# Optimization experiments

Measured on AMD Instinct MI355X. Metric: run time of the kernel, lower is better.

## Reference

```python
"""Hybrid diffusion / flow-matching backbone block: DEPTH layers of a shared trunk over [context prefix | latent tokens].

Inputs:  x (BATCH, SEQ, D_MODEL) noisy latent tokens on a GRID_W-wide latent grid,
         c (BATCH, D_MODEL) conditioning vector, ctx (BATCH, CTX_LEN, D_MODEL) context tokens,
         c_ctx (D_MODEL,) learned modulation vector for context tokens, plus per-layer weights (leading DEPTH axis).
Output:  latent stream (BATCH, SEQ, D_MODEL).
Each layer: sandwich-normed adaLN mixer sub-layer = parallel branches {multi-head latent attention, multi-scale pooling}
merged by per-channel sigmoid gates and one output projection; then a sandwich-normed adaLN SwiGLU FFN.
"""
import jax, jax.numpy as jnp
from jax import lax

D_MODEL = 1024
BATCH = 4
SEQ = 4096
DEPTH = 2

GRID_W = 64
CTX_LEN = 256
N_HEADS = 8
QK_NOPE = 128
QK_ROPE = 64
V_DIM = 128
Q_LORA = 256
KV_LORA = 128
POOL_W = 512
POOL_WINDOWS = (2, 4, 8, 16)
N_POOL_GROUPS = 4
POOL_GROUP = POOL_W // N_POOL_GROUPS
D_FF = -(-8 * D_MODEL // (3 * 256)) * 256
N_BRANCH = 2
N_MOD = 6
ROPE_THETA = 10000.0
ROPE_AXIS = QK_ROPE // 2
EPS = 1e-6
Q_BLOCK = 128
ATTN_SCALE = (QK_NOPE + QK_ROPE) ** -0.5

OFF_KV = Q_LORA
OFF_KR = OFF_KV + KV_LORA
OFF_POOL = OFF_KR + QK_ROPE
OFF_GATE = OFF_POOL + POOL_W
D_IN = OFF_GATE + N_BRANCH * D_MODEL


def rms_norm(x, g):
    x32 = x.astype(jnp.float32)
    y = x32 * lax.rsqrt(jnp.mean(x32 * x32, axis=-1, keepdims=True) + EPS)
    return (y * g.astype(jnp.float32)).astype(x.dtype)


def modulate(h, shift, scale):
    return h * (1.0 + scale) + shift


def axial_angles(n_tokens):
    rows = n_tokens // GRID_W
    row = jnp.repeat(jnp.arange(rows), GRID_W)
    col = jnp.tile(jnp.arange(GRID_W), rows)
    pos = jnp.stack([row, col], axis=-1).astype(jnp.float32)
    inv_freq = ROPE_THETA ** (-jnp.arange(0, ROPE_AXIS, 2, dtype=jnp.float32) / ROPE_AXIS)
    return pos[:, :, None] * inv_freq


def apply_rope_2d(x, ang):
    shp = x.shape
    xr = x.astype(jnp.float32).reshape(shp[:-1] + (2, 2, QK_ROPE // 4))
    x1, x2 = xr[..., 0, :], xr[..., 1, :]
    cos, sin = jnp.cos(ang), jnp.sin(ang)
    out = jnp.stack([x1 * cos - x2 * sin, x1 * sin + x2 * cos], axis=-2)
    return out.reshape(shp).astype(x.dtype)


def mla_queries(z_q, q_norm, w_uq):
    q = rms_norm(z_q, q_norm) @ w_uq
    q = q.reshape(q.shape[:-1] + (N_HEADS, QK_NOPE + QK_ROPE))
    return q[..., :QK_NOPE], q[..., QK_NOPE:]


def mla_keys_values(z_kv, kv_norm, w_ukv):
    kv = rms_norm(z_kv, kv_norm) @ w_ukv
    kv = kv.reshape(kv.shape[:-1] + (N_HEADS, QK_NOPE + V_DIM))
    return kv[..., :QK_NOPE], kv[..., QK_NOPE:]


def attend(q_nope, q_rope, k_nope, k_rope, v):
    s = jnp.einsum('bqhd,bkhd->bhqk', q_nope, k_nope) + jnp.einsum('bqhr,bkr->bhqk', q_rope, k_rope)
    p = jax.nn.softmax(s.astype(jnp.float32) * ATTN_SCALE, axis=-1).astype(v.dtype)
    return jnp.einsum('bhqk,bkhd->bqhd', p, v)


def attend_blocked(q_nope, q_rope, k_nope, k_rope, v):
    b, t = q_nope.shape[:2]
    nb = t // Q_BLOCK
    qn = q_nope.reshape(b, nb, Q_BLOCK, N_HEADS, QK_NOPE).swapaxes(0, 1)
    qr = q_rope.reshape(b, nb, Q_BLOCK, N_HEADS, QK_ROPE).swapaxes(0, 1)
    o = lax.map(lambda qs: attend(qs[0], qs[1], k_nope, k_rope, v), (qn, qr))
    return o.swapaxes(0, 1).reshape(b, t, N_HEADS, V_DIM)


def multiscale_pool(u, w_pool, pool_scale, w_o_pool):
    b, t = u.shape[:2]
    cs = jnp.pad(jnp.cumsum(u.astype(jnp.float32), axis=1), ((0, 0), (1, 0), (0, 0)))
    pos = jnp.arange(t)
    groups = []
    for g, w in enumerate(POOL_WINDOWS):
        lo = jnp.clip(pos - w // 2, 0, t)
        hi = jnp.clip(pos + (w - w // 2), 0, t)
        sl = slice(g * POOL_GROUP, (g + 1) * POOL_GROUP)
        csg = cs[:, :, sl]
        mean = (csg[:, hi] - csg[:, lo]) / (hi - lo).astype(jnp.float32)[None, :, None]
        groups.append(mean.astype(u.dtype) - u[:, :, sl])
    d = jnp.stack(groups, axis=2)
    y = jnp.einsum('btgc,gce->btge', d, w_pool).reshape(b, t, POOL_W) * pool_scale
    return y @ w_o_pool


def mix_branches(z, o_att, w_o_mla, w_pool, pool_scale, w_o_pool, w_out):
    b, t = z.shape[:2]
    o_pool = multiscale_pool(z[..., OFF_POOL:OFF_GATE], w_pool, pool_scale, w_o_pool)
    gates = jax.nn.sigmoid(z[..., OFF_GATE:]).reshape(b, t, N_BRANCH, D_MODEL)
    merged = gates[:, :, 0] * (o_att.reshape(b, t, N_HEADS * V_DIM) @ w_o_mla) + gates[:, :, 1] * o_pool
    return merged @ w_out


def swiglu(h, w_gate, w_up, w_down):
    return (jax.nn.silu(h @ w_gate) * (h @ w_up)) @ w_down


def setup_inputs(seed: int = 0) -> dict:
    key = jax.random.key(seed)
    ks = jax.random.split(key, 24)
    f32 = jnp.float32

    def nrm(k, shape, fan_in):
        return jax.random.normal(k, shape, f32) * fan_in ** -0.5

    def gain(k, shape):
        return 1.0 + 0.05 * jax.random.normal(k, shape, f32)

    return {
        'x': jax.random.normal(ks[0], (BATCH, SEQ, D_MODEL), f32),
        'c': jax.random.normal(ks[1], (BATCH, D_MODEL), f32),
        'ctx': jax.random.normal(ks[2], (BATCH, CTX_LEN, D_MODEL), f32),
        'c_ctx': jax.random.normal(ks[3], (D_MODEL,), f32),
        'w_ada': nrm(ks[4], (DEPTH, D_MODEL, N_MOD * D_MODEL), D_MODEL),
        'b_ada': 0.01 * jax.random.normal(ks[5], (DEPTH, N_MOD * D_MODEL), f32),
        'g_pre_mix': gain(ks[6], (DEPTH, D_MODEL)),
        'w_in': nrm(ks[7], (DEPTH, D_MODEL, D_IN), D_MODEL),
        'q_norm': gain(ks[8], (DEPTH, Q_LORA)),
        'w_uq': nrm(ks[9], (DEPTH, Q_LORA, N_HEADS * (QK_NOPE + QK_ROPE)), Q_LORA),
        'kv_norm': gain(ks[10], (DEPTH, KV_LORA)),
        'w_ukv': nrm(ks[11], (DEPTH, KV_LORA, N_HEADS * (QK_NOPE + V_DIM)), KV_LORA),
        'w_o_mla': nrm(ks[12], (DEPTH, N_HEADS * V_DIM, D_MODEL), N_HEADS * V_DIM),
        'w_pool': nrm(ks[13], (DEPTH, N_POOL_GROUPS, POOL_GROUP, POOL_GROUP), POOL_GROUP),
        'pool_scale': 1.0 + 0.1 * jax.random.normal(ks[14], (DEPTH, POOL_W), f32),
        'w_o_pool': nrm(ks[15], (DEPTH, POOL_W, D_MODEL), POOL_W),
        'w_out': nrm(ks[16], (DEPTH, D_MODEL, D_MODEL), D_MODEL),
        'g_post_mix': gain(ks[17], (DEPTH, D_MODEL)),
        'g_pre_ffn': gain(ks[18], (DEPTH, D_MODEL)),
        'w_ffn_gate': nrm(ks[19], (DEPTH, D_MODEL, D_FF), D_MODEL),
        'w_ffn_up': nrm(ks[20], (DEPTH, D_MODEL, D_FF), D_MODEL),
        'w_ffn_down': nrm(ks[21], (DEPTH, D_FF, D_MODEL), D_FF),
        'g_post_ffn': gain(ks[22], (DEPTH, D_MODEL)),
    }


def reference(x, c, ctx, c_ctx, w_ada, b_ada, g_pre_mix, w_in, q_norm, w_uq, kv_norm, w_ukv, w_o_mla,
              w_pool, pool_scale, w_o_pool, w_out, g_post_mix, g_pre_ffn, w_ffn_gate, w_ffn_up, w_ffn_down,
              g_post_ffn):
    b, t, _ = x.shape
    ang = axial_angles(t).astype(x.dtype)
    xc = ctx
    for l in range(DEPTH):
        last = l == DEPTH - 1
        mod_x = (jax.nn.silu(c) @ w_ada[l] + b_ada[l]).reshape(b, 1, N_MOD, D_MODEL)
        mod_c = (jax.nn.silu(c_ctx) @ w_ada[l] + b_ada[l]).reshape(1, 1, N_MOD, D_MODEL)

        h = modulate(rms_norm(x, g_pre_mix[l]), mod_x[:, :, 1], mod_x[:, :, 0])
        hc = modulate(rms_norm(xc, g_pre_mix[l]), mod_c[:, :, 1], mod_c[:, :, 0])
        z = h @ w_in[l]
        if last:
            zc_kv = hc @ w_in[l][:, OFF_KV:OFF_POOL]
        else:
            zc = hc @ w_in[l]
            zc_kv = zc[..., OFF_KV:OFF_POOL]
        kc_nope, vc = mla_keys_values(zc_kv[..., :KV_LORA], kv_norm[l], w_ukv[l])
        kc_rope = zc_kv[..., KV_LORA:]
        q_nope, q_rope = mla_queries(z[..., :OFF_KV], q_norm[l], w_uq[l])
        q_rope = apply_rope_2d(q_rope, ang[:, None])
        k_nope, v = mla_keys_values(z[..., OFF_KV:OFF_KR], kv_norm[l], w_ukv[l])
        k_rope = apply_rope_2d(z[..., OFF_KR:OFF_POOL], ang)
        o = attend_blocked(q_nope, q_rope,
                           jnp.concatenate([kc_nope, k_nope], axis=1),
                           jnp.concatenate([kc_rope, k_rope], axis=1),
                           jnp.concatenate([vc, v], axis=1))
        y = mix_branches(z, o, w_o_mla[l], w_pool[l], pool_scale[l], w_o_pool[l], w_out[l])
        x = x + mod_x[:, :, 2] * rms_norm(y, g_post_mix[l])
        if not last:
            qc_nope, qc_rope = mla_queries(zc[..., :OFF_KV], q_norm[l], w_uq[l])
            oc = attend(qc_nope, qc_rope, kc_nope, kc_rope, vc)
            yc = mix_branches(zc, oc, w_o_mla[l], w_pool[l], pool_scale[l], w_o_pool[l], w_out[l])
            xc = xc + mod_c[:, :, 2] * rms_norm(yc, g_post_mix[l])

        hf = modulate(rms_norm(x, g_pre_ffn[l]), mod_x[:, :, 4], mod_x[:, :, 3])
        x = x + mod_x[:, :, 5] * rms_norm(swiglu(hf, w_ffn_gate[l], w_ffn_up[l], w_ffn_down[l]), g_post_ffn[l])
        if not last:
            hfc = modulate(rms_norm(xc, g_pre_ffn[l]), mod_c[:, :, 4], mod_c[:, :, 3])
            xc = xc + mod_c[:, :, 5] * rms_norm(swiglu(hfc, w_ffn_gate[l], w_ffn_up[l], w_ffn_down[l]), g_post_ffn[l])
    return x
```

## Files before the change

kernel.hip:

```cpp
#include <hip/hip_runtime.h>
#include <hip/hip_cooperative_groups.h>
#include <cstdio>
#include <cstdint>
namespace cg = cooperative_groups;

#ifndef USE_MFMA_GEMM
#define USE_MFMA_GEMM 1
#endif
#ifndef GEMM_MASK
#define GEMM_MASK 0xff
#endif
#define GEMM_ON(k) ((GEMM_MASK >> (k)) & 1)
#ifndef PROBE_DUP
#define PROBE_DUP 0
#endif
#define DUP(k) ((PROBE_DUP >> (k)) & 1)
#ifndef ATTN_ABL
#define ATTN_ABL 0
#endif
#ifndef GEMM_ALIGN
#define GEMM_ALIGN true
#endif
#ifndef GEMM_SP2
#define GEMM_SP2 true
#endif
#ifndef USE_ATTN2
#define USE_ATTN2 1
#endif
#ifndef NATIVE_PV
#define NATIVE_PV 1
#endif
#ifndef ATTN2_DMA
#define ATTN2_DMA 1
#endif
#ifndef ATTN2_MSEG
#define ATTN2_MSEG 1
#endif
#ifndef XS_BF16
#define XS_BF16 1
#endif
#ifndef SM_NEGM
#define SM_NEGM 1
#endif
#ifndef POOL2
#define POOL2 1
#endif
#ifndef ATTN2_PM
#define ATTN2_PM 0
#endif
#ifndef ATTN2_PV
#define ATTN2_PV 0
#endif
#ifndef ATTN2_GSEL
#define ATTN2_GSEL 0
#endif
#ifndef USE_CG_FIRST
#define USE_CG_FIRST 2
#endif
#ifndef USE_MFMA_ATTN
#define USE_MFMA_ATTN 1
#endif

constexpr int DM = 1024, NB = 4, SEQ = 4096, DEPTH = 2, CTX = 256, NH = 8;
constexpr int QL = 256, KVL = 128, ROPE = 64, PW = 512, DFF = 2816, DIN = 3008, NMOD = 6;
constexpr int OFF_KV = 256, OFF_KR = 384, OFF_POOL = 448, OFF_GATE = 960;
constexpr int NCTX = NB * CTX;
constexpr int MROWS = NCTX + NB * SEQ;
constexpr int ZAW = 960, QW = NH * 192, KW = 192, NIN = 3072, NGU = 2 * DFF;
constexpr int KPB = CTX + SEQ;
constexpr float EPS = 1e-6f;
constexpr float C2 = 0.07216878364870322f * 1.4426950408889634f;
constexpr int NTHREADS = 512, NWAVES = 8;
constexpr int LZY0 = (MROWS / 256) * (DM / 256) - 256;
constexpr int LDS_BYTES = 147456;

typedef unsigned short bf16_t;
typedef short bf16x8 __attribute__((ext_vector_type(8)));
typedef float f32x4 __attribute__((ext_vector_type(4)));
typedef float f32x2 __attribute__((ext_vector_type(2)));
typedef float f32x16 __attribute__((ext_vector_type(16)));
typedef unsigned u32x4 __attribute__((ext_vector_type(4)));
typedef unsigned u32x2 __attribute__((ext_vector_type(2)));

constexpr size_t MiB = 1u << 20;
constexpr size_t WS_CTL = 0;
constexpr size_t WS_MOD = 1 * MiB;
constexpr size_t WS_TAB = WS_MOD + 256 * 1024;
constexpr size_t WS_RSTDQ = WS_TAB + 16 * 1024;
constexpr size_t WS_XC = 2 * MiB;
constexpr size_t WS_W = 6 * MiB;
constexpr size_t W_IN = 0, W_Q = W_IN + (size_t)NIN * DM, W_O = W_Q + (size_t)QW * QL, W_PC = W_O + (size_t)DM * DM, W_OUT = W_PC + (size_t)DM * PW,
                 W_GU = W_OUT + (size_t)DM * DM, W_DN = W_GU + (size_t)NGU * DM, W_END = W_DN + (size_t)DM * DFF;
constexpr size_t LW_BYTES = W_END * 2;
constexpr size_t WS_AR = WS_W + 2 * LW_BYTES + (MiB - (2 * LW_BYTES) % MiB) % MiB;
constexpr size_t AR_G0 = WS_AR, AR_Y = AR_G0, AR_F = AR_G0;
constexpr size_t AR_G1 = WS_AR + 34 * MiB, AR_HF = AR_G1;
constexpr size_t AR_Q = WS_AR + 68 * MiB, AR_H = AR_Q, AR_MG = AR_Q, AR_ACT = AR_Q;
constexpr size_t AR_ZA = WS_AR + 119 * MiB, AR_O = AR_ZA;
constexpr size_t AR_D = WS_AR + 151 * MiB;
constexpr size_t AR_KL = WS_AR + 168 * MiB;
constexpr size_t WS_SLZ = WS_AR + 175 * MiB;
constexpr size_t AR_SLD = AR_G1;
constexpr int NSD = DFF / 256;
constexpr size_t WS_END = WS_SLZ + 4 * MiB;
static_assert(WS_END <= 256 * MiB, "workspace map exceeds 256 MiB");
static_assert((size_t)MROWS * ZAW * 2 <= 32 * MiB && (size_t)MROWS * DFF * 2 <= 100 * MiB - 6 * MiB, "arena");

__device__ __forceinline__ unsigned cvt_pk_bf16(float lo, float hi) { unsigned r; asm volatile("v_cvt_pk_bf16_f32 %0, %1, %2" : "=v"(r) : "v"(lo), "v"(hi)); return r; }
__device__ __forceinline__ float bf2f(unsigned short u) { return __uint_as_float((unsigned)u << 16); }
__device__ __forceinline__ float bflo(unsigned u) { return __uint_as_float(u << 16); }
__device__ __forceinline__ float bfhi(unsigned u) { return __uint_as_float(u & 0xffff0000u); }
__device__ __forceinline__ float wave_sum(float v) {
#pragma unroll
    for (int o = 1; o < 64; o <<= 1) v += __shfl_xor(v, o);
    return v;
}
__device__ __forceinline__ float sigmoidf_(float x) { return __builtin_amdgcn_rcpf(1.f + __builtin_amdgcn_exp2f(x * -1.4426950408889634f)); }

#ifndef USE_WT_STORES
#define USE_WT_STORES 1
#endif
__device__ __forceinline__ void st16(void* p, u32x4 v) {
#if USE_WT_STORES
    asm volatile("global_store_dwordx4 %0, %1, off sc1\n\ts_nop 1" :: "v"((__attribute__((address_space(1))) void*)p), "v"(v) : "memory");
#else
    *(u32x4*)p = v;
#endif
}
struct Args { const float* in[23]; float* out; unsigned char* ws; int ph_lo, ph_hi; };
typedef const __attribute__((address_space(4))) Args* KArgs;
__device__ __forceinline__ KArgs kargs() { KArgs p = (KArgs)__builtin_amdgcn_kernarg_segment_ptr(); asm volatile("" : "+s"(p)); return p; }
typedef __attribute__((address_space(1))) unsigned char* gws_t;
typedef __attribute__((address_space(1))) float* gout_t;
struct Ctx {
    gout_t out; gws_t ws;
    int tid, lane, wave, G, bid;
    __device__ __forceinline__ const float* in(int i) const { return kargs()->in[i]; }
};
__device__ __forceinline__ float* xs_row(const Ctx& C, int r) { return r < NCTX ? (float*)(C.ws + WS_XC) + (size_t)r * DM : (float*)(C.out + (size_t)(r - NCTX) * DM); }
__device__ __forceinline__ const float* xin_row(const Ctx& C, int r) { return r < NCTX ? C.in(2) + (size_t)r * DM : C.in(0) + (size_t)(r - NCTX) * DM; }
__device__ __forceinline__ int mod_slot(int r) { return r < NCTX ? 4 : (r - NCTX) / SEQ; }
__device__ __forceinline__ int key_index(int r) { return r < NCTX ? (r / CTX) * KPB + (r % CTX) : ((r - NCTX) / SEQ) * KPB + CTX + (r - NCTX) % SEQ; }

constexpr int BM = 256, NXCD = 8, WGM = 8;
struct Unit { int pm, pn, koff, ks; };
template <int LDA, int LDB, int KK> struct Gemm { const bf16_t* A; const bf16_t* Bt; static constexpr int lda = LDA, ldb = LDB, K = KK; };
struct StaticOrder {
    int nM, nN, nwg, G, c, pm0;
    __device__ void init(int nM_, int nN_, int G_, int c_, int pm0_ = 0) { nM = nM_; nN = nN_; nwg = nM * nN; G = G_; c = c_; pm0 = pm0_; }
    __device__ bool next(int i, Unit& u) const {
        const long L = (long)i * G + c; if (L >= nwg) return false;
        int wgid = (int)L; { const int q = nwg / NXCD, r = nwg % NXCD, xcd = wgid % NXCD, off = wgid / NXCD; wgid = (xcd < r ? xcd * (q + 1) : r * (q + 1) + (xcd - r) * q) + off; }
        const int nig = WGM * nN, gid = wgid / nig, fm = gid * WGM, gsz = (nM - fm) < WGM ? (nM - fm) : WGM;
        u.pm = pm0 + fm + ((wgid % nig) % gsz); u.pn = (wgid % nig) / gsz; u.koff = 0; u.ks = 0; return true;
    }
    __device__ __forceinline__ void a_ready(const Unit&) const {}
// ... 711 lines not shown
  for (int r = 0; r < 16; r += 2) { const float ra = __builtin_amdgcn_rcpf(li_l[crow(r, hi)]), rb = __builtin_amdgcn_rcpf(li_l[crow(r + 1, hi)]);
#pragma unroll
    for (int d0 = 0; d0 < 4; ++d0) { const float a = o[d0][r] * ra, b = o[d0][r + 1] * rb;
      const float recv = __shfl_xor(odd ? a : b, 1);
      const unsigned w = odd ? cvt_pk_bf16(recv, b) : cvt_pk_bf16(a, recv);
      const int orow = crow(odd ? r + 1 : r, hi);
      *(unsigned*)(Ow + (size_t)orow * DM + d0 * 32 + (r32 & ~1)) = w; } }
#undef STAGE_LOAD
#undef STAGE_WRITE
#undef RESC
#undef QKT
#if ATTN2_DMA
#undef DMA_K
#undef DMA_V
#undef VM0
#endif
}
#undef SBAR
}

template <class Src>
__device__ __forceinline__ void transpose_item(bf16_t* WT, int K, int item, int nblk, float* scr, int lane, const Src& src, const bool NTS = false) {
    const int kb = item / nblk, nb = item % nblk, k0 = 64 * kb, n0 = 32 * nb;
    float tv[32];
#pragma unroll
    for (int i = 0; i < 32; ++i) tv[i] = src(k0 + 2 * i + (lane >> 5), n0 + (lane & 31));
#pragma unroll
    for (int i = 0; i < 32; ++i) { const int kk = 2 * i + (lane >> 5); scr[kk * 33 + (lane & 31)] = tv[i]; }
    asm volatile("s_waitcnt lgkmcnt(0)" ::: "memory");
    const int c = lane & 7;
#pragma unroll
    for (int j = 0; j < 4; ++j) { const int n = (lane >> 3) + 8 * j; const float* s = scr + (8 * c) * 33 + n;
        u32x4 o; o.x = cvt_pk_bf16(s[0 * 33], s[1 * 33]); o.y = cvt_pk_bf16(s[2 * 33], s[3 * 33]); o.z = cvt_pk_bf16(s[4 * 33], s[5 * 33]); o.w = cvt_pk_bf16(s[6 * 33], s[7 * 33]);
        if (NTS) __builtin_nontemporal_store(o, (u32x4*)(WT + (size_t)(n0 + n) * K + k0 + 8 * c)); else *(u32x4*)(WT + (size_t)(n0 + n) * K + k0 + 8 * c) = o; }
    asm volatile("s_waitcnt lgkmcnt(0)" ::: "memory");
}
template <bool R_DFAST = false, class PF, class RF>
__device__ __forceinline__ void fold_tile(bf16_t* out, int Kout, unsigned char* lds, const PF& P, const RF& R) {
    float* Ps = (float*)lds;
    float* Rt = Ps + 64 * 132;
    bf16_t* Os = (bf16_t*)(Rt + 64 * 132);
    const int t = threadIdx.x;
    __syncthreads();
    { float pv[16], rv[16];
#pragma unroll
      for (int j = 0; j < 16; ++j) { const int i = t + j * NTHREADS; pv[j] = P(i >> 7, i & 127); }
#pragma unroll
      for (int j = 0; j < 16; ++j) { const int i = t + j * NTHREADS; rv[j] = R(R_DFAST ? (i & 127) : (i >> 6), R_DFAST ? (i >> 7) : (i & 63)); }
#pragma unroll
      for (int j = 0; j < 16; ++j) { const int i = t + j * NTHREADS; Ps[(i >> 7) * 132 + (i & 127)] = pv[j]; }
#pragma unroll
      for (int j = 0; j < 16; ++j) { const int i = t + j * NTHREADS; const int d = R_DFAST ? (i & 127) : (i >> 6), nn = R_DFAST ? (i >> 7) : (i & 63); Rt[nn * 132 + d] = rv[j]; } }
    __syncthreads();
    const int nn = t >> 3, kq = t & 7;
    float a[8];
#pragma unroll
    for (int i = 0; i < 8; ++i) a[i] = 0.f;
    for (int d4 = 0; d4 < 32; ++d4) { const f32x4 r = *(const f32x4*)(Rt + nn * 132 + d4 * 4);
#pragma unroll
        for (int i = 0; i < 8; ++i) { const f32x4 p = *(const f32x4*)(Ps + (kq + 8 * i) * 132 + d4 * 4); a[i] += p.x * r.x + p.y * r.y + p.z * r.z + p.w * r.w; } }
#pragma unroll
    for (int i = 0; i < 8; ++i) Os[nn * 72 + kq + 8 * i] = (bf16_t)(cvt_pk_bf16(a[i], 0.f) & 0xffffu);
    __syncthreads();
    *(u32x4*)(out + (size_t)nn * Kout + kq * 8) = *(const u32x4*)(Os + nn * 72 + kq * 8);
}

__device__ __forceinline__ void p0_transposes(const Ctx& C, unsigned char* lds, const int l, const int worker, const int nw) {
    {
        float* scr = (float*)(lds + C.wave * 16384);
        const int gw = worker * NWAVES + C.wave, NGW = nw * NWAVES;
        constexpr int I_IN = (DM / 64) * (NIN / 32), I_QR = (QL / 64) * (NH * 64 / 32), I_OUT = (DM / 64) * (DM / 32), I_GU = (DM / 64) * (NGU / 32), I_DN = (DFF / 64) * (DM / 32);
        constexpr int PER_LAYER = I_IN + I_QR + I_OUT + I_GU + I_DN;
        for (int it = gw; it < PER_LAYER; it += NGW) {
            int r = it;
            bf16_t* W = (bf16_t*)(C.ws + WS_W + (size_t)l * LW_BYTES);
            if (r < I_IN) { const float* w = C.in(7) + (size_t)l * DM * DIN;
                transpose_item(W + W_IN, DM, r, NIN / 32, scr, C.lane, [=](int k, int n) { const float v = __builtin_nontemporal_load(w + (size_t)k * DIN + (n < DIN ? n : DIN - 1)); return n < DIN ? v : 0.f; }, l > 0); continue; } r -= I_IN;
            if (r < I_QR) { const float* w = C.in(9) + (size_t)l * QL * QW; const float* gq = C.in(8) + l * QL;
                const int nblk = NH * 64 / 32, kb = r / nblk, nb = r % nblk, hh = nb >> 1, e0 = (nb & 1) * 32;
                bf16_t* dst = W + W_Q + (size_t)(hh * 192 + 128 + e0 - 32 * nb) * QL;
                transpose_item(dst, QL, kb * nblk + nb, nblk, scr, C.lane, [=](int k, int n) { const int e = n & 63, hd = n >> 6, p = e >> 1, comp = e & 1;
                    return w[(size_t)k * QW + hd * 192 + 128 + (p >> 4) * 32 + comp * 16 + (p & 15)] * gq[k] * C2; }, l > 0); continue; } r -= I_QR;
            if (r < I_OUT) { const float* w = C.in(16) + (size_t)l * DM * DM;
                transpose_item(W + W_OUT, DM, r, DM / 32, scr, C.lane, [=](int k, int n) { return __builtin_nontemporal_load(w + (size_t)k * DM + n); }, l > 0); continue; } r -= I_OUT;
            if (r < I_GU) { const float* wg = C.in(19) + (size_t)l * DM * DFF; const float* wu = C.in(20) + (size_t)l * DM * DFF;
                transpose_item(W + W_GU, DM, r, NGU / 32, scr, C.lane, [=](int k, int n) { const int tile = n >> 8, hf = (n >> 7) & 1, cc = n & 127; return __builtin_nontemporal_load((hf ? wu : wg) + (size_t)k * DFF + tile * 128 + cc); }, l > 0); continue; } r -= I_GU;
            { const float* w = C.in(21) + (size_t)l * DFF * DM;
                transpose_item(W + W_DN, DFF, r, DM / 32, scr, C.lane, [=](int k, int n) { return __builtin_nontemporal_load(w + (size_t)k * DM + n); }, l > 0); }
        }
    }
}
__device__ __forceinline__ void p0_folds(const Ctx& C, unsigned char* lds, const int l, const int worker, const int nw) {
    {
        constexpr int T_Q = NH * 2 * 4, T_O = 16 * 16, T_PC = 16 * 8, PER_LAYER = T_Q + T_O + T_PC;
        for (int it = worker; it < PER_LAYER; it += nw) {
            int r = it;
            bf16_t* W = (bf16_t*)(C.ws + WS_W + (size_t)l * LW_BYTES);
            const float* w_uq = C.in(9) + (size_t)l * QL * QW; const float* w_ukv = C.in(11) + (size_t)l * KVL * 2048; const float* gq = C.in(8) + l * QL;
            if (r < T_Q) { const int hh = r >> 3, jt = (r >> 2) & 1, itile = r & 3;
                fold_tile<true>(W + W_Q + (size_t)(hh * 192 + jt * 64) * QL + itile * 64, QL, lds,
                          [=](int kk, int d) { const int i = itile * 64 + kk; return w_uq[(size_t)i * QW + hh * 192 + d] * gq[i] * C2; },
                          [=](int d, int nn) { return w_ukv[(size_t)(jt * 64 + nn) * 2048 + hh * 256 + d]; });
                continue; } r -= T_Q;
            if (r < T_O) { const int nt = r >> 4, kt = r & 15, hh = kt >> 1, j0 = (kt & 1) * 64; const float* w_o = C.in(12) + (size_t)l * DM * DM;
                fold_tile(W + W_O + (size_t)(nt * 64) * DM + hh * 128 + j0, DM, lds,
                          [=](int kk, int d) { return w_ukv[(size_t)(j0 + kk) * 2048 + hh * 256 + 128 + d]; },
                          [=](int d, int nn) { return w_o[(size_t)(hh * 128 + d) * DM + nt * 64 + nn]; });
                continue; } r -= T_O;
            { const int nt = r >> 3, kt = r & 7, gg = kt >> 1, c0 = (kt & 1) * 64; const float* w_pool = C.in(13) + ((size_t)l * 4 + gg) * 128 * 128; const float* psc = C.in(14) + l * PW + gg * 128;
              const float* w_op = C.in(15) + (size_t)l * PW * DM;
                fold_tile(W + W_PC + (size_t)(nt * 64) * PW + gg * 128 + c0, PW, lds,
                          [=](int kk, int d) { return w_pool[(size_t)(c0 + kk) * 128 + d] * psc[d]; },
                          [=](int d, int nn) { return w_op[(size_t)(gg * 128 + d) * DM + nt * 64 + nn]; }); }
        }
    }
    __syncthreads();
}
__device__ __forceinline__ void p0_mod_tab(const Ctx& C, unsigned char* lds) {
    const float* w_ada = C.in(4); const float* b_ada = C.in(5);
    {
        float* sv = (float*)lds;
        float* red = sv + 5 * DM;
        float* MOD = (float*)(C.ws + WS_MOD);
        const int t = C.tid, ks = t >> 6, cc = t & 63;
        bool have = false;
        for (int it = C.bid; it < DEPTH * (NMOD * DM / 64); it += C.G) {
            const int l = it / (NMOD * DM / 64), n0 = (it % (NMOD * DM / 64)) * 64;
            __syncthreads();
            if (!have) { for (int i = t; i < 5 * DM; i += NTHREADS) { const int s = i / DM, k = i % DM; const float* src = s < 4 ? C.in(1) + s * DM : C.in(3); const float v = src[k]; sv[i] = v / (1.f + __expf(-v)); } have = true; __syncthreads(); }
            float a0 = 0, a1 = 0, a2 = 0, a3 = 0, a4 = 0;
            const float* Wp = w_ada + (size_t)l * DM * (NMOD * DM) + n0 + cc;
#pragma unroll 32
            for (int k = ks * 128; k < ks * 128 + 128; ++k) { const float w = __builtin_nontemporal_load(Wp + (size_t)k * (NMOD * DM)); a0 += sv[k] * w; a1 += sv[DM + k] * w; a2 += sv[2 * DM + k] * w; a3 += sv[3 * DM + k] * w; a4 += sv[4 * DM + k] * w; }
            red[(ks * 5 + 0) * 64 + cc] = a0; red[(ks * 5 + 1) * 64 + cc] = a1; red[(ks * 5 + 2) * 64 + cc] = a2; red[(ks * 5 + 3) * 64 + cc] = a3; red[(ks * 5 + 4) * 64 + cc] = a4;
            __syncthreads();
            if (t < 320) { const int s = t >> 6; float v = b_ada[l * NMOD * DM + n0 + cc];
#pragma unroll
                for (int q = 0; q < 8; ++q) v += red[(q * 5 + s) * 64 + cc];
                MOD[((size_t)l * 5 + s) * NMOD * DM + n0 + cc] = v; }
        }
        __syncthreads();
    }
    if (C.bid == C.G - 1) {
        f32x2* tab = (f32x2*)(C.ws + WS_TAB);
        for (int i = C.tid; i < 64 * 16; i += NTHREADS) { const int pos = i >> 4, f = i & 15; const float inv = powf(10000.f, -(float)(2 * f) / 32.f), ang = (float)pos * inv;
            tab[i] = (f32x2){cosf(ang), sinf(ang)}; }
    }
}

__device__ __forceinline__ void row_pass(const Ctx& C, int row_lo, int row_hi, bool from_input, const bf16_t* Yb, const float* gpost, int kg,
                                         bf16_t* hdst, const float* gpre, const float* mod_res, const float* mod_h, int ksc, int ksh, const bf16_t* slab = nullptr) {
    const int gw = C.bid * NWAVES + C.wave, NGW = C.G * NWAVES, lane = C.lane;
    for (int r = row_lo + gw; r < row_hi; r += NGW) {
        const int slot = mod_slot(r);
        f32x4 x[4], y[4], gp[4], mg[4], gq[4], sc[4], sh[4];
        if (!XS_BF16 || !Yb || from_input) {
            const f32x4* xr = (const f32x4*)((!Yb || from_input) ? xin_row(C, r) : xs_row(C, r)) + lane;
#pragma unroll
            for (int j = 0; j < 4; ++j) x[j] = __builtin_nontemporal_load(xr + 64 * j);
        } else {
            const u32x2* xr = (const u32x2*)xs_row(C, r) + lane;
#pragma unroll
            for (int j = 0; j < 4; ++j) { const u32x2 xx = __builtin_nontemporal_load(xr + 64 * j); x[j] = (f32x4){bflo(xx.x), bfhi(xx.x), bflo(xx.y), bfhi(xx.y)}; }
        }
        if (Yb) {
            const u32x2* yr = (const u32x2*)(Yb + (size_t)r * DM) + lane;
            if (slab && r < NCTX) {
#pragma unroll
                for (int j = 0; j < 4; ++j) { y[j] = (f32x4){0.f, 0.f, 0.f, 0.f};
                    for (int ks = 0; ks < NSD; ++ks) { const u32x2 yy = ((const u32x2*)(slab + ((size_t)ks * NCTX + r) * DM))[lane + 64 * j]; y[j] += (f32x4){bflo(yy.x), bfhi(yy.x), bflo(yy.y), bfhi(yy.y)}; } }
            } else {
#pragma unroll
                for (int j = 0; j < 4; ++j) { const u32x2 yy = __builtin_nontemporal_load(yr + 64 * j); y[j] = (f32x4){bflo(yy.x), bfhi(yy.x), bflo(yy.y), bfhi(yy.y)}; }
            }
            const float* mgp = mod_res + (size_t)slot * NMOD * DM + kg * DM;
#pragma unroll
            for (int j = 0; j < 4; ++j) { gp[j] = ((const f32x4*)gpost)[lane + 64 * j]; mg[j] = ((const f32x4*)mgp)[lane + 64 * j]; }
        }
        if (hdst) {
            const float* msc = mod_h + (size_t)slot * NMOD * DM + ksc * DM; const float* msh = mod_h + (size_t)slot * NMOD * DM + ksh * DM;
#pragma unroll
            for (int j = 0; j < 4; ++j) { gq[j] = ((const f32x4*)gpre)[lane + 64 * j]; sc[j] = ((const f32x4*)msc)[lane + 64 * j]; sh[j] = ((const f32x4*)msh)[lane + 64 * j]; }
        }
        if (Yb) {
            float ss = 0.f;
#pragma unroll
            for (int j = 0; j < 4; ++j) ss += y[j].x * y[j].x + y[j].y * y[j].y + y[j].z * y[j].z + y[j].w * y[j].w;
            const float rstd = rsqrtf(wave_sum(ss) * (1.f / DM) + EPS);
            float* xp = xs_row(C, r);
#pragma unroll
            for (int j = 0; j < 4; ++j) { x[j] = x[j] + mg[j] * (y[j] * rstd * gp[j]);
                if (!XS_BF16 || !hdst) __builtin_nontemporal_store(x[j], (f32x4*)xp + lane + 64 * j);
                else { u32x2 w; w.x = cvt_pk_bf16(x[j].x, x[j].y); w.y = cvt_pk_bf16(x[j].z, x[j].w); __builtin_nontemporal_store(w, (u32x2*)xp + lane + 64 * j); } }
        }
        if (hdst) {
            float ss = 0.f;
#pragma unroll
            for (int j = 0; j < 4; ++j) ss += x[j].x * x[j].x + x[j].y * x[j].y + x[j].z * x[j].z + x[j].w * x[j].w;
            const float rstd = rsqrtf(wave_sum(ss) * (1.f / DM) + EPS);
            u32x2* hp = (u32x2*)(hdst + (size_t)r * DM) + lane;
#pragma unroll
            for (int j = 0; j < 4; ++j) { const f32x4 hv = x[j] * rstd * gq[j] * (sc[j] + 1.f) + sh[j]; u32x2 w; w.x = cvt_pk_bf16(hv.x, hv.y); w.y = cvt_pk_bf16(hv.z, hv.w); hp[64 * j] = w; }
        }
    }
}

template <int HW>
__device__ __forceinline__ void pool_strip(const bf16_t* ZA, bf16_t* D, int r0, int seq_lo, int seq_hi, int c) {
    float ps[33]; ps[0] = 0.f;
    float v8[16];
    unsigned short raw[32];
#pragma unroll
    for (int i = 0; i < 32; ++i) { int r = r0 - 8 + i; r = r < seq_lo ? seq_lo : (r >= seq_hi ? seq_hi - 1 : r); raw[i] = ZA[(size_t)r * ZAW + OFF_POOL + c]; }
#pragma unroll
    for (int i = 0; i < 32; ++i) { const int r = r0 - 8 + i; const float v = (r >= seq_lo && r < seq_hi) ? bf2f(raw[i]) : 0.f; ps[i + 1] = ps[i] + v; if (i >= 8 && i < 24) v8[i - 8] = v; }
#pragma unroll
    for (int j = 0; j < 16; ++j) { const int pos = r0 + j; int lo = pos - HW; if (lo < seq_lo) lo = seq_lo; int hi = pos + HW; if (hi > seq_hi) hi = seq_hi;
        const float mean = (ps[j + 8 + HW] - ps[j + 8 - HW]) * __builtin_amdgcn_rcpf((float)(hi - lo));
        D[(size_t)pos * PW + c] = (bf16_t)(cvt_pk_bf16(mean - v8[j], 0.f) & 0xffffu); }
}
template <int HW>
__device__ __forceinline__ void pool_strip2(const bf16_t* ZA, bf16_t* D, int r0, int seq_lo, int seq_hi, int c) {
    float pa[33], pb[33]; pa[0] = 0.f; pb[0] = 0.f;
    float va[16], vb[16];
    unsigned raw[32];
#pragma unroll
    for (int i = 0; i < 32; ++i) { int r = r0 - 8 + i; r = r < seq_lo ? seq_lo : (r >= seq_hi ? seq_hi - 1 : r); raw[i] = *(const unsigned*)(ZA + (size_t)r * ZAW + OFF_POOL + c); }
#pragma unroll
    for (int i = 0; i < 32; ++i) { const int r = r0 - 8 + i; const bool in = (r >= seq_lo && r < seq_hi); const float a = in ? bflo(raw[i]) : 0.f, b = in ? bfhi(raw[i]) : 0.f;
        pa[i + 1] = pa[i] + a; pb[i + 1] = pb[i] + b; if (i >= 8 && i < 24) { va[i - 8] = a; vb[i - 8] = b; } }
#pragma unroll
    for (int j = 0; j < 16; ++j) { const int pos = r0 + j; int lo = pos - HW; if (lo < seq_lo) lo = seq_lo; int hi = pos + HW; if (hi > seq_hi) hi = seq_hi;
        const float rc = __builtin_amdgcn_rcpf((float)(hi - lo));
        const float ma = (pa[j + 8 + HW] - pa[j + 8 - HW]) * rc, mb = (pb[j + 8 + HW] - pb[j + 8 - HW]) * rc;
        *(unsigned*)(D + (size_t)pos * PW + c) = cvt_pk_bf16(ma - va[j], mb - vb[j]); }
}
// ... 120 lines not shown
        sum = 0u; cnt = 0u; mine = 0u;
#pragma unroll
        for (unsigned j = 0; j < 16; ++j) { const unsigned c = xb_ld(&bar[XB_XCNT(j)]); sum += c; cnt += (c > 0u) ? 1u : 0u; mine = (j == x) ? c : mine; }
        if (sum == G) break;
        __builtin_amdgcn_s_sleep(1);
        if ((++sp & 255u) == 0u) { if (xb_ld(&bar[XB_TMO])) break; if (sp > XB_SPIN_CAP) { atomicAdd(&bar[XB_TMO], 1u); break; } }
    }
    nloc = mine > 0u ? mine : 1u; nx = cnt > 0u ? cnt : 1u;
}

__device__ __forceinline__ void xcd_barrier(const XcdBarrier& b) {
    asm volatile("s_waitcnt vmcnt(0)" ::: "memory");
    __syncthreads();
    if (threadIdx.x == 0) {
        unsigned* bar = b.bar;
        __builtin_amdgcn_s_waitcnt(0);
        unsigned nloc = b.st[0], nx = b.st[1];
        if (nloc == 0u) { xcd_barrier_complete(bar, b.x, nloc, nx); b.st[0] = nloc; b.st[1] = nx; }
        const unsigned old = xb_add(&bar[XB_XSUB(b.x)], 1u);
        const unsigned gen = old / nloc;
        if (old + 1u == (gen + 1u) * nloc) {
            __builtin_amdgcn_fence(__ATOMIC_RELEASE, "agent");
            asm volatile("s_waitcnt vmcnt(0)" ::: "memory");
            const unsigned og = xb_add(&bar[XB_TOP], 1u);
            const unsigned tg = og / nx;
            if (og + 1u == (tg + 1u) * nx) xb_add(&bar[XB_TOPGEN], 1u);
            else XB_SPIN(xb_ld(&bar[XB_TOPGEN]) == tg, bar);
            __builtin_amdgcn_fence(__ATOMIC_ACQUIRE, "agent");
            xb_add(&bar[XB_XGEN(b.x)], 1u);
            asm volatile("s_waitcnt vmcnt(0)" ::: "memory");
        } else {
            XB_SPIN(xb_ld(&bar[XB_XGEN(b.x)]) == gen, bar);
            __builtin_amdgcn_fence(__ATOMIC_ACQUIRE, "agent");
            asm volatile("s_waitcnt vmcnt(0)" ::: "memory");
        }
    }
    __syncthreads();
}

#define RUN(k) (ph_lo <= (k) && (k) < ph_hi)
#define SEAM() do { if (RUN(phase) && RUN(phase + 1)) { if (USE_CG_FIRST == 1 && phase == 0) grid.sync(); else xcd_barrier(bar); } ++phase; asm volatile("" : "+s"(C.ws), "+s"(C.out), "+s"(C.bid), "+s"(C.G)); ws = C.ws; } while (0)
#define MOD ((float*)(ws + WS_MOD))
#define W ((const bf16_t*)(ws + WS_W + (size_t)l * LW_BYTES))
#define modl (MOD + (size_t)l * 5 * NMOD * DM)
template <int l>
__device__ __forceinline__ void run_layer(Ctx& C, unsigned char* lds, cg::grid_group& grid, const XcdBarrier& bar, int& phase, const int ph_lo, const int ph_hi) {
    gws_t ws = C.ws;
        const bool last = (l == DEPTH - 1);
        constexpr int TM0 = (l == 0) ? 0 : NCTX / BM, TMN = MROWS / BM - TM0;
        constexpr int ROW0 = TM0 * BM;
        if (RUN(phase)) {
            { Gemm<DM, DM, DM> g{(const bf16_t*)(ws + AR_H), W + W_IN}; StaticOrder S; S.init(TMN, NIN / BM, C.G, C.bid, TM0);
              EpiZ E{(bf16_t*)(ws + AR_ZA), (bf16_t*)(ws + AR_G0), (bf16_t*)(ws + AR_G1)}; if (GEMM_ON(0)) gemm_phase_any(lds, g, S, E); if (DUP(3)) gemm_phase_any(lds, g, S, E); }
            if (l > 0) {
              Gemm<DM, DM, 256> g{(const bf16_t*)(ws + AR_H), W + W_IN}; SplitOrder S; S.init(NCTX / BM, 1, 4, 256, C.G, (C.bid + 128) % C.G, 0, 1);
              EpiSlab<256, NCTX, true> E{(void*)(ws + WS_SLZ), 256}; gemm_phase_any(lds, g, S, E); }
        }
        SEAM();
        if (RUN(phase)) {
            { Gemm<ZAW, QL, QL> g{(const bf16_t*)(ws + AR_ZA), W + W_Q}; StaticOrder S; S.init(TMN, QW / BM, C.G, C.bid, TM0);
              EpiN<0, QW> E{(bf16_t*)(ws + AR_Q), nullptr, nullptr}; if (GEMM_ON(1)) gemm_phase_any(lds, g, S, E); }
            p3a_rowops(C, l); if (DUP(2)) p3a_rowops(C, l);
        }
        SEAM();
        if (RUN(phase)) {
            { Gemm<PW, PW, PW> g{(const bf16_t*)(ws + AR_D), W + W_PC}; StaticOrder S; S.init(TMN, DM / BM, C.G, C.bid, TM0);
              EpiN<1> E{(bf16_t*)(ws + AR_G1), nullptr, nullptr}; if (GEMM_ON(2)) gemm_phase_any(lds, g, S, E); }
            if (DUP(1)) attn_phase<ATTN_ABL>(C, lds, l); attn_phase(C, lds, l);
        }
        SEAM();
        if (RUN(phase)) { Gemm<DM, DM, DM> g{(const bf16_t*)(ws + AR_O), W + W_O}; StaticOrder S; S.init(TMN, DM / BM, C.G, C.bid, TM0);
            EpiN<2> E{(bf16_t*)(ws + AR_MG), (const bf16_t*)(ws + AR_G0), (const bf16_t*)(ws + AR_G1)}; if (GEMM_ON(3)) gemm_phase_any(lds, g, S, E); if (DUP(6)) gemm_phase_any(lds, g, S, E);
            if (l == 0 && DEPTH > 1 && C.bid >= LZY0) p0_transposes(C, lds, 1, C.bid - LZY0, C.G - LZY0); }
        SEAM();
        if (RUN(phase)) { Gemm<DM, DM, DM> g{(const bf16_t*)(ws + AR_MG), W + W_OUT}; StaticOrder S; S.init(TMN, DM / BM, C.G, C.bid, TM0);
            EpiN<0> E{(bf16_t*)(ws + AR_Y), nullptr, nullptr}; if (GEMM_ON(4)) gemm_phase_any(lds, g, S, E);
            if (l == 0 && DEPTH > 1 && C.bid >= LZY0) p0_folds(C, lds, 1, C.bid - LZY0, C.G - LZY0); }
        SEAM();
        if (RUN(phase)) row_pass(C, ROW0, MROWS, l == 0, (const bf16_t*)(ws + AR_Y), C.in(17) + l * DM, 2, (bf16_t*)(ws + AR_HF), C.in(18) + l * DM, modl, modl, 3, 4);
        SEAM();
        if (RUN(phase)) { Gemm<DM, DM, DM> g{(const bf16_t*)(ws + AR_HF), W + W_GU}; StaticOrder S; S.init(TMN, NGU / BM, C.G, C.bid, TM0);
            EpiGU E{(bf16_t*)(ws + AR_ACT)}; if (GEMM_ON(5)) gemm_phase_any(lds, g, S, E); if (DUP(4)) gemm_phase_any(lds, g, S, E); }
        SEAM();
        if (RUN(phase)) {
            { Gemm<DFF, DFF, DFF> g{(const bf16_t*)(ws + AR_ACT), W + W_DN}; StaticOrder S; S.init(MROWS / BM - NCTX / BM, DM / BM, C.G, C.bid, NCTX / BM);
              EpiN<0> E{(bf16_t*)(ws + AR_F), nullptr, nullptr}; if (GEMM_ON(6)) gemm_phase_any(lds, g, S, E); if (DUP(5)) gemm_phase_any(lds, g, S, E); }
            if (l == 0) {
              Gemm<DFF, DFF, 256> g{(const bf16_t*)(ws + AR_ACT), W + W_DN}; SplitOrder S; S.init(NCTX / BM, DM / BM, NSD, 256, C.G, C.bid, 0, 0);
              EpiSlab<DM, NCTX, false> E{(void*)(ws + AR_SLD), 0}; gemm_phase_any(lds, g, S, E); }
        }
        SEAM();
        if (RUN(phase)) row_pass(C, ROW0, MROWS, false, (const bf16_t*)(ws + AR_F), C.in(22) + l * DM, 5, last ? nullptr : (bf16_t*)(ws + AR_H),
                                 last ? nullptr : C.in(6) + (l + 1) * DM, modl, last ? nullptr : modl + 5 * NMOD * DM, 0, 1, l == 0 ? (const bf16_t*)(ws + AR_SLD) : nullptr);
        if (!last) SEAM();
}

__global__ void __launch_bounds__(NTHREADS, 2) mega_fwd(Args a) {
    extern __shared__ __attribute__((aligned(16))) unsigned char lds[];
    cg::grid_group grid = cg::this_grid();
    const int tid_ = threadIdx.x;
    Ctx C{(gout_t)a.out, (gws_t)a.ws, tid_, tid_ & 63, __builtin_amdgcn_readfirstlane(tid_ >> 6), (int)gridDim.x, (int)blockIdx.x};
    gws_t ws = C.ws;
    int phase = 0;
    const int ph_lo = a.ph_lo, ph_hi = a.ph_hi;
    if (USE_CG_FIRST == 2 && ph_lo > ph_hi) grid.sync();
    volatile LAS unsigned* bst = (volatile LAS unsigned*)((LAS unsigned char*)lds + LDS_BYTES - 64);
    if (tid_ < 2) bst[tid_] = 0u;
    __syncthreads();
    const XcdBarrier bar = xcd_barrier_post((unsigned*)(C.ws + WS_CTL) + 4096, bst);

#ifndef DIS_P0
    if (RUN(phase)) { p0_transposes(C, lds, 0, C.bid, C.G); p0_folds(C, lds, 0, C.bid, C.G); p0_mod_tab(C, lds); }
#endif
    SEAM();
    if (RUN(phase)) { row_pass(C, 0, MROWS, true, nullptr, nullptr, 0, (bf16_t*)(ws + AR_H), C.in(6), nullptr, MOD, 0, 1); if (DUP(7)) row_pass(C, 0, MROWS, true, nullptr, nullptr, 0, (bf16_t*)(ws + AR_H), C.in(6), nullptr, MOD, 0, 1); }
    SEAM();
    run_layer<0>(C, lds, grid, bar, phase, ph_lo, ph_hi);
    run_layer<1>(C, lds, grid, bar, phase, ph_lo, ph_hi);
}

constexpr int N_PHASES = 2 + 9 * DEPTH;

extern "C" void kernel_launch(void* const* d_in, const int* in_sizes, int n_in, void* d_out, int out_size, void* d_ws, size_t ws_size, hipStream_t stream) {
    static int grid = 0;
    if (grid == 0) {
        if (n_in != 23 || out_size != NB * SEQ * DM || ws_size < WS_END) { fprintf(stderr, "kernel_launch: unexpected shapes (n_in %d out %d ws %zu need %zu)\n", n_in, out_size, ws_size, (size_t)WS_END); grid = -1; return; }
        int dev = 0, cus = 0, per_cu = 0;
        (void)hipGetDevice(&dev); (void)hipDeviceGetAttribute(&cus, hipDeviceAttributeMultiprocessorCount, dev);
        if (hipFuncSetAttribute((const void*)mega_fwd, hipFuncAttributeMaxDynamicSharedMemorySize, LDS_BYTES) != hipSuccess) { fprintf(stderr, "kernel_launch: hipFuncSetAttribute failed\n"); grid = -1; return; }
        if (hipOccupancyMaxActiveBlocksPerMultiprocessor(&per_cu, (const void*)mega_fwd, NTHREADS, LDS_BYTES) != hipSuccess || per_cu < 1) { fprintf(stderr, "kernel_launch: occupancy query says %d\n", per_cu); per_cu = 1; }
        (void)hipGetLastError();
        grid = cus;
        fprintf(stderr, "kernel_launch: grid %d (cus %d, per_cu %d), ws %zu\n", grid, cus, per_cu, ws_size);
    }
    if (grid < 0) return;
    (void)hipMemsetAsync((char*)d_ws + WS_CTL, 0, 64 * 1024, stream);
    Args a{};
    for (int i = 0; i < 23; ++i) a.in[i] = (const float*)d_in[i];
    a.out = (float*)d_out; a.ws = (unsigned char*)d_ws; a.ph_lo = 0; a.ph_hi = N_PHASES;
    void* args[] = {&a};
    hipError_t e = hipLaunchCooperativeKernel((const void*)mega_fwd, dim3(grid), dim3(NTHREADS), args, LDS_BYTES, stream);
    if (e != hipSuccess) fprintf(stderr, "kernel_launch: cooperative launch failed: %s (grid %d)\n", hipGetErrorString(e), grid);
}
```

Before: 1.895 ms.

## Defer weight prep into idle phases, MFMA fold tiles, widen mod GEMV, chunk row passes

The layer-0 fold and the later weight transposes move out of the prologue phase. They now run on blocks left idle during the first input GEMM, and some layer-1 transposes run on blocks idle after attention. The fold tile inner product is recomputed with fp32 32x32x2 MFMA, using a split-K reduction through LDS. The adaLN modulation GEMV is widened to f32x4 loads over 16 column quads. Row passes give each wave a contiguous run of latent rows so per-slot modulation vectors are reloaded only when the slot changes. Together these aim to shrink the serial prologue and idle tails, at the cost of more schedule coupling to a grid of 256 blocks.

Result: faster. 1.832 ms (-3.3%).

```diff
diff --git a/kernel.hip b/kernel.hip
--- a/kernel.hip
+++ b/kernel.hip
@@ -44,6 +44,21 @@
 #endif
 #ifndef POOL2
 #define POOL2 1
+#endif
+#ifndef MOD_WIDE
+#define MOD_WIDE 1
+#endif
+#ifndef FOLD_MFMA
+#define FOLD_MFMA 1
+#endif
+#ifndef P0_LAZY
+#define P0_LAZY 1
+#endif
+#ifndef HOST_ATTN
+#define HOST_ATTN 3800
+#endif
+#ifndef ROW_CHUNK
+#define ROW_CHUNK 1
 #endif
 #ifndef ATTN2_PM
 #define ATTN2_PM 0
@@ -102,6 +117,7 @@
 constexpr size_t WS_SLZ = WS_AR + 175 * MiB;
 constexpr size_t AR_SLD = AR_G1;
 constexpr int NSD = DFF / 256;
+constexpr int TR_R0 = (DM / 64) * (NIN / 32) + (QL / 64) * (NH * 64 / 32);
 constexpr size_t WS_END = WS_SLZ + 4 * MiB;
 static_assert(WS_END <= 256 * MiB, "workspace map exceeds 256 MiB");
 static_assert((size_t)MROWS * ZAW * 2 <= 32 * MiB && (size_t)MROWS * DFF * 2 <= 100 * MiB - 6 * MiB, "arena");
@@ -919,6 +935,27 @@
 #pragma unroll
       for (int j = 0; j < 16; ++j) { const int i = t + j * NTHREADS; const int d = R_DFAST ? (i & 127) : (i >> 6), nn = R_DFAST ? (i >> 7) : (i & 63); Rt[nn * 132 + d] = rv[j]; } }
     __syncthreads();
+#if FOLD_MFMA
+    { const int wv = t >> 6, ln = t & 63, i32 = ln & 31, kbit = ln >> 5, ib = wv & 1, jb = (wv >> 1) & 1, dh = wv >> 2;
+      float* red = (float*)(Os + 64 * 72);
+      f32x16 acc = {};
+      const float* ra = Rt + (ib * 32 + i32) * 132 + dh * 64 + 4 * kbit; const float* pb = Ps + (jb * 32 + i32) * 132 + dh * 64 + 4 * kbit;
+#pragma unroll
+      for (int m = 0; m < 8; ++m) { const f32x4 av = *(const f32x4*)(ra + 8 * m), bv = *(const f32x4*)(pb + 8 * m);
+          acc = __builtin_amdgcn_mfma_f32_32x32x2f32(av.x, bv.x, acc, 0, 0, 0); acc = __builtin_amdgcn_mfma_f32_32x32x2f32(av.y, bv.y, acc, 0, 0, 0);
+          acc = __builtin_amdgcn_mfma_f32_32x32x2f32(av.z, bv.z, acc, 0, 0, 0); acc = __builtin_amdgcn_mfma_f32_32x32x2f32(av.w, bv.w, acc, 0, 0, 0); }
+      if (dh == 1) {
+#pragma unroll
+          for (int r = 0; r < 16; ++r) red[((wv & 3) * 16 + r) * 64 + ln] = acc[r]; }
+      __syncthreads();
+      if (dh == 0) {
+#pragma unroll
+          for (int r = 0; r < 16; ++r) { const float v = acc[r] + red[((wv & 3) * 16 + r) * 64 + ln]; const int nn_ = ib * 32 + (r & 3) + 8 * (r >> 2) + 4 * kbit;
+              Os[nn_ * 72 + jb * 32 + i32] = (bf16_t)(cvt_pk_bf16(v, 0.f) & 0xffffu); } }
+    }
+    __syncthreads();
+    { const int nn = t >> 3, kq = t & 7; *(u32x4*)(out + (size_t)nn * Kout + kq * 8) = *(const u32x4*)(Os + nn * 72 + kq * 8); }
+#else
     const int nn = t >> 3, kq = t & 7;
     float a[8];
 #pragma unroll
@@ -930,15 +967,16 @@
     for (int i = 0; i < 8; ++i) Os[nn * 72 + kq + 8 * i] = (bf16_t)(cvt_pk_bf16(a[i], 0.f) & 0xffffu);
     __syncthreads();
     *(u32x4*)(out + (size_t)nn * Kout + kq * 8) = *(const u32x4*)(Os + nn * 72 + kq * 8);
-}
-
-__device__ __forceinline__ void p0_transposes(const Ctx& C, unsigned char* lds, const int l, const int worker, const int nw) {
+#endif
+}
+
+__device__ __forceinline__ void p0_transposes(const Ctx& C, unsigned char* lds, const int l, const int worker, const int nw, const int r_lo = 0, const int r_hi = 1 << 30) {
     {
         float* scr = (float*)(lds + C.wave * 16384);
         const int gw = worker * NWAVES + C.wave, NGW = nw * NWAVES;
         constexpr int I_IN = (DM / 64) * (NIN / 32), I_QR = (QL / 64) * (NH * 64 / 32), I_OUT = (DM / 64) * (DM / 32), I_GU = (DM / 64) * (NGU / 32), I_DN = (DFF / 64) * (DM / 32);
         constexpr int PER_LAYER = I_IN + I_QR + I_OUT + I_GU + I_DN;
-        for (int it = gw; it < PER_LAYER; it += NGW) {
+        for (int it = r_lo + gw; it < (r_hi < PER_LAYER ? r_hi : PER_LAYER); it += NGW) {
             int r = it;
             bf16_t* W = (bf16_t*)(C.ws + WS_W + (size_t)l * LW_BYTES);
             if (r < I_IN) { const float* w = C.in(7) + (size_t)l * DM * DIN;
@@ -995,6 +1033,27 @@
             const int l = it / (NMOD * DM / 64), n0 = (it % (NMOD * DM / 64)) * 64;
             __syncthreads();
             if (!have) { for (int i = t; i < 5 * DM; i += NTHREADS) { const int s = i / DM, k = i % DM; const float* src = s < 4 ? C.in(1) + s * DM : C.in(3); const float v = src[k]; sv[i] = v / (1.f + __expf(-v)); } have = true; __syncthreads(); }
+#if MOD_WIDE
+            { const int cq = t & 15, kg = t >> 4; f32x4 acc[5];
+#pragma unroll
+              for (int s_ = 0; s_ < 5; ++s_) acc[s_] = (f32x4){0.f, 0.f, 0.f, 0.f};
+              const float* Wq = w_ada + (size_t)l * DM * (NMOD * DM) + n0 + 4 * cq;
+#pragma unroll
+              for (int hb = 0; hb < 2; ++hb) { f32x4 w[16];
+#pragma unroll
+                for (int i = 0; i < 16; ++i) w[i] = __builtin_nontemporal_load((const f32x4*)(Wq + (size_t)(kg * 32 + hb * 16 + i) * (NMOD * DM)));
+#pragma unroll
+                for (int i = 0; i < 16; ++i) { const int k = kg * 32 + hb * 16 + i;
+#pragma unroll
+                  for (int s_ = 0; s_ < 5; ++s_) acc[s_] += w[i] * sv[s_ * DM + k]; } }
+#pragma unroll
+              for (int s_ = 0; s_ < 5; ++s_) *(f32x4*)(red + (kg * 5 + s_) * 64 + 4 * cq) = acc[s_]; }
+            __syncthreads();
+            if (t < 320) { const int s = t >> 6; float v = b_ada[l * NMOD * DM + n0 + cc];
+#pragma unroll
+                for (int q = 0; q < 32; ++q) v += red[(q * 5 + s) * 64 + cc];
+                MOD[((size_t)l * 5 + s) * NMOD * DM + n0 + cc] = v; }
+#else
             float a0 = 0, a1 = 0, a2 = 0, a3 = 0, a4 = 0;
             const float* Wp = w_ada + (size_t)l * DM * (NMOD * DM) + n0 + cc;
 #pragma unroll 32
@@ -1005,6 +1064,7 @@
 #pragma unroll
                 for (int q = 0; q < 8; ++q) v += red[(q * 5 + s) * 64 + cc];
                 MOD[((size_t)l * 5 + s) * NMOD * DM + n0 + cc] = v; }
+#endif
         }
         __syncthreads();
     }
@@ -1018,6 +1078,50 @@
 __device__ __forceinline__ void row_pass(const Ctx& C, int row_lo, int row_hi, bool from_input, const bf16_t* Yb, const float* gpost, int kg,
                                          bf16_t* hdst, const float* gpre, const float* mod_res, const float* mod_h, int ksc, int ksh, const bf16_t* slab = nullptr) {
     const int gw = C.bid * NWAVES + C.wave, NGW = C.G * NWAVES, lane = C.lane;
+#if ROW_CHUNK
+    const int nctx = (row_lo < NCTX) ? ((row_hi < NCTX ? row_hi : NCTX) - row_lo) : 0, lat_lo = row_lo + nctx;
+    const int nstr = (gw < nctx) ? (nctx - gw + NGW - 1) / NGW : 0;
+    const int per = (row_hi - lat_lo + NGW - 1) / NGW, rbeg = lat_lo + gw * per, rend0 = (rbeg + per < row_hi) ? rbeg + per : row_hi, nrun = rend0 > rbeg ? rend0 - rbeg : 0;
+    f32x4 gp[4], mg[4], gq[4], sc[4], sh[4];
+    if (Yb) {
+#pragma unroll
+        for (int j = 0; j < 4; ++j) gp[j] = ((const f32x4*)gpost)[lane + 64 * j]; }
+    if (hdst) {
+#pragma unroll
+        for (int j = 0; j < 4; ++j) gq[j] = ((const f32x4*)gpre)[lane + 64 * j]; }
+    int cur_slot = -1;
+    for (int it_ = 0; it_ < nstr + nrun; ++it_) {
+        const int r = it_ < nstr ? row_lo + gw + it_ * NGW : rbeg + (it_ - nstr);
+        const int slot = mod_slot(r);
+        f32x4 x[4], y[4];
+        if (slot != cur_slot) { cur_slot = slot;
+            if (Yb) { const float* mgp = mod_res + (size_t)slot * NMOD * DM + kg * DM;
+#pragma unroll
+                for (int j = 0; j < 4; ++j) mg[j] = ((const f32x4*)mgp)[lane + 64 * j]; }
+            if (hdst) { const float* msc = mod_h + (size_t)slot * NMOD * DM + ksc * DM; const float* msh = mod_h + (size_t)slot * NMOD * DM + ksh * DM;
+#pragma unroll
+                for (int j = 0; j < 4; ++j) { sc[j] = ((const f32x4*)msc)[lane + 64 * j]; sh[j] = ((const f32x4*)msh)[lane + 64 * j]; } } }
+        if (!XS_BF16 || !Yb || from_input) {
+            const f32x4* xr = (const f32x4*)((!Yb || from_input) ? xin_row(C, r) : xs_row(C, r)) + lane;
+#pragma unroll
+            for (int j = 0; j < 4; ++j) x[j] = __builtin_nontemporal_load(xr + 64 * j);
+        } else {
+            const u32x2* xr = (const u32x2*)xs_row(C, r) + lane;
+#pragma unroll
+            for (int j = 0; j < 4; ++j) { const u32x2 xx = __builtin_nontemporal_load(xr + 64 * j); x[j] = (f32x4){bflo(xx.x), bfhi(xx.x), bflo(xx.y), bfhi(xx.y)}; }
+        }
+        if (Yb) {
+            const u32x2* yr = (const u32x2*)(Yb + (size_t)r * DM) + lane;
+            if (slab && r < NCTX) {
+#pragma unroll
+                for (int j = 0; j < 4; ++j) { y[j] = (f32x4){0.f, 0.f, 0.f, 0.f};
+                    for (int ks = 0; ks < NSD; ++ks) { const u32x2 yy = ((const u32x2*)(slab + ((size_t)ks * NCTX + r) * DM))[lane + 64 * j]; y[j] += (f32x4){bflo(yy.x), bfhi(yy.x), bflo(yy.y), bfhi(yy.y)}; } }
+            } else {
+#pragma unroll
+                for (int j = 0; j < 4; ++j) { const u32x2 yy = __builtin_nontemporal_load(yr + 64 * j); y[j] = (f32x4){bflo(yy.x), bfhi(yy.x), bflo(yy.y), bfhi(yy.y)}; }
+            }
+        }
+#else
     for (int r = row_lo + gw; r < row_hi; r += NGW) {
         const int slot = mod_slot(r);
         f32x4 x[4], y[4], gp[4], mg[4], gq[4], sc[4], sh[4];
@@ -1049,6 +1153,7 @@
 #pragma unroll
             for (int j = 0; j < 4; ++j) { gq[j] = ((const f32x4*)gpre)[lane + 64 * j]; sc[j] = ((const f32x4*)msc)[lane + 64 * j]; sh[j] = ((const f32x4*)msh)[lane + 64 * j]; }
         }
+#endif
         if (Yb) {
             float ss = 0.f;
 #pragma unroll
@@ -1275,6 +1380,12 @@
         if (RUN(phase)) {
             { Gemm<DM, DM, DM> g{(const bf16_t*)(ws + AR_H), W + W_IN}; StaticOrder S; S.init(TMN, NIN / BM, C.G, C.bid, TM0);
               EpiZ E{(bf16_t*)(ws + AR_ZA), (bf16_t*)(ws + AR_G0), (bf16_t*)(ws + AR_G1)}; if (GEMM_ON(0)) gemm_phase_any(lds, g, S, E); if (DUP(3)) gemm_phase_any(lds, g, S, E); }
+#if P0_LAZY
+            if (l == 0) {
+              constexpr int NZ4 = (MROWS / BM) * (NIN / BM) - 3 * 256;
+              if (C.G == 256 && C.bid >= NZ4) { p0_folds(C, lds, 0, C.bid - NZ4, C.G - NZ4); p0_transposes(C, lds, 0, C.bid - NZ4, C.G - NZ4, TR_R0); }
+              else if (C.G != 256) { p0_folds(C, lds, 0, C.bid, C.G); p0_transposes(C, lds, 0, C.bid, C.G, TR_R0); } }
+#endif
             if (l > 0) {
               Gemm<DM, DM, 256> g{(const bf16_t*)(ws + AR_H), W + W_IN}; SplitOrder S; S.init(NCTX / BM, 1, 4, 256, C.G, (C.bid + 128) % C.G, 0, 1);
               EpiSlab<256, NCTX, true> E{(void*)(ws + WS_SLZ), 256}; gemm_phase_any(lds, g, S, E); }
@@ -1290,11 +1401,14 @@
             { Gemm<PW, PW, PW> g{(const bf16_t*)(ws + AR_D), W + W_PC}; StaticOrder S; S.init(TMN, DM / BM, C.G, C.bid, TM0);
               EpiN<1> E{(bf16_t*)(ws + AR_G1), nullptr, nullptr}; if (GEMM_ON(2)) gemm_phase_any(lds, g, S, E); }
             if (DUP(1)) attn_phase<ATTN_ABL>(C, lds, l); attn_phase(C, lds, l);
+#if HOST_ATTN
+            if (l == 0 && DEPTH > 1 && C.G == 256 && C.bid >= 16 && C.bid < 224) { __syncthreads(); p0_transposes(C, lds, 1, C.bid - 16, 208, 0, HOST_ATTN); }
+#endif
         }
         SEAM();
         if (RUN(phase)) { Gemm<DM, DM, DM> g{(const bf16_t*)(ws + AR_O), W + W_O}; StaticOrder S; S.init(TMN, DM / BM, C.G, C.bid, TM0);
             EpiN<2> E{(bf16_t*)(ws + AR_MG), (const bf16_t*)(ws + AR_G0), (const bf16_t*)(ws + AR_G1)}; if (GEMM_ON(3)) gemm_phase_any(lds, g, S, E); if (DUP(6)) gemm_phase_any(lds, g, S, E);
-            if (l == 0 && DEPTH > 1 && C.bid >= LZY0) p0_transposes(C, lds, 1, C.bid - LZY0, C.G - LZY0); }
+            if (l == 0 && DEPTH > 1 && C.bid >= LZY0) p0_transposes(C, lds, 1, C.bid - LZY0, C.G - LZY0, (HOST_ATTN && C.G == 256) ? HOST_ATTN : 0); }
         SEAM();
         if (RUN(phase)) { Gemm<DM, DM, DM> g{(const bf16_t*)(ws + AR_MG), W + W_OUT}; StaticOrder S; S.init(TMN, DM / BM, C.G, C.bid, TM0);
             EpiN<0> E{(bf16_t*)(ws + AR_Y), nullptr, nullptr}; if (GEMM_ON(4)) gemm_phase_any(lds, g, S, E);
@@ -1333,7 +1447,11 @@
     const XcdBarrier bar = xcd_barrier_post((unsigned*)(C.ws + WS_CTL) + 4096, bst);
 
 #ifndef DIS_P0
+#if P0_LAZY
+    if (RUN(phase)) { p0_transposes(C, lds, 0, C.bid, C.G, 0, TR_R0); p0_mod_tab(C, lds); }
+#else
     if (RUN(phase)) { p0_transposes(C, lds, 0, C.bid, C.G); p0_folds(C, lds, 0, C.bid, C.G); p0_mod_tab(C, lds); }
+#endif
 #endif
     SEAM();
     if (RUN(phase)) { row_pass(C, 0, MROWS, true, nullptr, nullptr, 0, (bf16_t*)(ws + AR_H), C.in(6), nullptr, MOD, 0, 1); if (DUP(7)) row_pass(C, 0, MROWS, true, nullptr, nullptr, 0, (bf16_t*)(ws + AR_H), C.in(6), nullptr, MOD, 0, 1); }
```
